# Kernel tuning notes

Hardware: AMD Instinct MI355X
Metric: run time of the kernel (lower is better)

## Reference

```python
"""Hybrid bidirectional encoder block (Hymba-style parallel head groups).

One trunk layer = RMSNorm -> single combined input projection whose columns are
partitioned between (A) a bidirectional S5 diagonal state-space group and (B) a
multi-head latent attention group (DeepSeek-V3 style, low-rank compressed q and kv,
decoupled rotary key), each group RMS-normalised, concatenated, single output
projection, residual add; then RMSNorm -> squared-ReLU MLP -> residual add.
A final RMSNorm follows the stack.

Inputs:  x_prompt (BATCH, SEQ, D_MODEL), x_sample (DEC_BATCH, DEC_SEQ, D_MODEL)
Outputs: (y_prompt (BATCH, SEQ, D_MODEL), y_sample (DEC_BATCH, DEC_SEQ, D_MODEL))
"""
import math
import jax, jax.numpy as jnp
from jax import lax

D_MODEL = 1024
BATCH = 8
SEQ = 4096
DEPTH = 1
DEC_BATCH = 1
DEC_SEQ = 16384

N_HEADS = 8
QK_NOPE = 64
QK_ROPE = 32
V_DIM = 64
Q_RANK = 256
KV_RANK = 128
ATTN_W = N_HEADS * V_DIM
Q_BLOCK = 128
ROPE_THETA = 10000.0
SSM_W = D_MODEL // 2
SSM_GROUP = 16
SSM_GROUPS = SSM_W // SSM_GROUP
SSM_STATE = 64
N_DIR = 2
DT_MIN = 1e-3
DT_MAX = 1e-1
IN_W = Q_RANK + KV_RANK + QK_ROPE + SSM_W
MIX_W = ATTN_W + SSM_W
D_FF = 4 * D_MODEL
EPS = 1e-6


def rms_norm(x, g):
    xf = x.astype(jnp.float32)
    y = xf * lax.rsqrt(jnp.mean(xf * xf, axis=-1, keepdims=True) + EPS)
    return (y * g.astype(jnp.float32)).astype(x.dtype)


def rope_tables(length):
    pos = jnp.arange(length, dtype=jnp.float32)
    inv = ROPE_THETA ** (-jnp.arange(0, QK_ROPE, 2, dtype=jnp.float32) / QK_ROPE)
    ang = pos[:, None] * inv[None, :]
    return jnp.cos(ang), jnp.sin(ang)


def apply_rope(x, cos, sin):
    half = QK_ROPE // 2
    xf = x.astype(jnp.float32)
    x1, x2 = xf[..., :half], xf[..., half:]
    return jnp.concatenate([x1 * cos - x2 * sin, x2 * cos + x1 * sin], axis=-1).astype(x.dtype)


def mla_attention(c_q, c_kv, k_rope_raw, q_norm_g, w_uq, kv_norm_g, w_ukv):
    b, l, _ = c_q.shape
    q = (rms_norm(c_q, q_norm_g) @ w_uq).reshape(b, l, N_HEADS, QK_NOPE + QK_ROPE)
    kv = (rms_norm(c_kv, kv_norm_g) @ w_ukv).reshape(b, l, N_HEADS, QK_NOPE + V_DIM)
    k_nope, v = kv[..., :QK_NOPE], kv[..., QK_NOPE:]
    cos, sin = rope_tables(l)
    q_rope = apply_rope(q[..., QK_NOPE:], cos[:, None, :], sin[:, None, :])
    k_rope = apply_rope(k_rope_raw, cos, sin)
    q = jnp.concatenate([q[..., :QK_NOPE], q_rope], axis=-1)
    k = jnp.concatenate(
        [k_nope, jnp.broadcast_to(k_rope[:, :, None, :], (b, l, N_HEADS, QK_ROPE))], axis=-1)
    scale = 1.0 / math.sqrt(QK_NOPE + QK_ROPE)
    nb = l // Q_BLOCK
    q_blocks = q.reshape(b, nb, Q_BLOCK, N_HEADS, QK_NOPE + QK_ROPE).transpose(1, 0, 2, 3, 4)

    def attend(qb):
        s = jnp.einsum('bqhd,bkhd->bhqk', qb, k).astype(jnp.float32) * scale
        p = jax.nn.softmax(s, axis=-1).astype(v.dtype)
        return jnp.einsum('bhqk,bkhd->bqhd', p, v)

    o = lax.map(attend, q_blocks)
    return o.transpose(1, 0, 2, 3, 4).reshape(b, l, ATTN_W)


def _ssm_combine(left, right):
    a1, b1 = left
    a2, b2 = right
    return a1 * a2, a2 * b1 + b2


def s5_bidirectional_glu(u, lam_re, lam_im, log_dt, b_re, b_im, c_re, c_im, d_skip, w_glu, b_glu):
    bsz, l, _ = u.shape
    ug = u.astype(jnp.float32).reshape(bsz, l, SSM_GROUPS, SSM_GROUP)
    uc = ug.astype(jnp.complex64)
    y = jnp.zeros_like(ug)
    for d in range(N_DIR):
        lam = lax.complex(lam_re[d].astype(jnp.float32), lam_im[d].astype(jnp.float32))
        dt = jnp.exp(log_dt[d].astype(jnp.float32))[:, None]
        a_bar = jnp.exp(lam * dt)
        b_mat = lax.complex(b_re[d].astype(jnp.float32), b_im[d].astype(jnp.float32))
        c_mat = lax.complex(c_re[d].astype(jnp.float32), c_im[d].astype(jnp.float32))
        b_bar = ((a_bar - 1.0) / lam)[..., None] * b_mat
        bu = jnp.einsum('blgh,gnh->blgn', uc, b_bar)
        a_seq = jnp.broadcast_to(a_bar, bu.shape)
        _, states = lax.associative_scan(_ssm_combine, (a_seq, bu), axis=1, reverse=(d == 1))
        y = y + jnp.real(jnp.einsum('blgn,ghn->blgh', states, c_mat))
    y = y + d_skip.astype(jnp.float32).reshape(SSM_GROUPS, SSM_GROUP) * ug
    y = y.reshape(bsz, l, SSM_W).astype(u.dtype)
    g = jax.nn.gelu(y)
    return g * jax.nn.sigmoid(g @ w_glu + b_glu)


def encoder_layer(x, norm1_g, w_in, q_norm_g, w_uq, kv_norm_g, w_ukv,
                  lam_re, lam_im, log_dt, b_re, b_im, c_re, c_im, d_skip, w_glu, b_glu,
                  attn_out_g, ssm_out_g, w_out, norm2_g, w_mlp1, w_mlp2):
    h = rms_norm(x, norm1_g)
    proj = h @ w_in
    c_q, c_kv, k_rope, u = jnp.split(
        proj, [Q_RANK, Q_RANK + KV_RANK, Q_RANK + KV_RANK + QK_ROPE], axis=-1)
    a = mla_attention(c_q, c_kv, k_rope, q_norm_g, w_uq, kv_norm_g, w_ukv)
    s = s5_bidirectional_glu(u, lam_re, lam_im, log_dt, b_re, b_im, c_re, c_im,
                             d_skip, w_glu, b_glu)
    mixed = jnp.concatenate([rms_norm(a, attn_out_g), rms_norm(s, ssm_out_g)], axis=-1)
    x = x + mixed @ w_out
    h = rms_norm(x, norm2_g)
    x = x + jnp.square(jax.nn.relu(h @ w_mlp1)) @ w_mlp2
    return x


def trunk(x, norm1_g, w_in, q_norm_g, w_uq, kv_norm_g, w_ukv,
          lam_re, lam_im, log_dt, b_re, b_im, c_re, c_im, d_skip, w_glu, b_glu,
          attn_out_g, ssm_out_g, w_out, norm2_g, w_mlp1, w_mlp2, final_g):
    for i in range(DEPTH):
        x = encoder_layer(x, norm1_g[i], w_in[i], q_norm_g[i], w_uq[i], kv_norm_g[i], w_ukv[i],
                          lam_re[i], lam_im[i], log_dt[i], b_re[i], b_im[i], c_re[i], c_im[i],
                          d_skip[i], w_glu[i], b_glu[i], attn_out_g[i], ssm_out_g[i], w_out[i],
                          norm2_g[i], w_mlp1[i], w_mlp2[i])
    return rms_norm(x, final_g)


def setup_inputs(seed: int = 0) -> dict:
    key = jax.random.key(seed)
    ks = jax.random.split(key, 32)
    f32 = jnp.float32

    def nrm(k, shape, scale):
        return jax.random.normal(k, shape, f32) * scale

    def gain(k, shape):
        return 1.0 + 0.02 * jax.random.normal(k, shape, f32)

    G, N, H = SSM_GROUPS, SSM_STATE, SSM_GROUP
    lam_re = -0.5 + 0.01 * jax.random.normal(ks[8], (DEPTH, N_DIR, G, N), f32)
    lam_im = math.pi * jnp.arange(N, dtype=f32) + 0.01 * jax.random.normal(ks[9], (DEPTH, N_DIR, G, N), f32)
    log_dt = jax.random.uniform(ks[10], (DEPTH, N_DIR, G), f32,
                                minval=math.log(DT_MIN), maxval=math.log(DT_MAX))
    return {
        "x_prompt": jax.random.normal(ks[0], (BATCH, SEQ, D_MODEL), f32),
        "x_sample": jax.random.normal(ks[1], (DEC_BATCH, DEC_SEQ, D_MODEL), f32),
        "norm1_g": gain(ks[2], (DEPTH, D_MODEL)),
        "w_in": nrm(ks[3], (DEPTH, D_MODEL, IN_W), D_MODEL ** -0.5),
        "q_norm_g": gain(ks[4], (DEPTH, Q_RANK)),
        "w_uq": nrm(ks[5], (DEPTH, Q_RANK, N_HEADS * (QK_NOPE + QK_ROPE)), Q_RANK ** -0.5),
        "kv_norm_g": gain(ks[6], (DEPTH, KV_RANK)),
        "w_ukv": nrm(ks[7], (DEPTH, KV_RANK, N_HEADS * (QK_NOPE + V_DIM)), KV_RANK ** -0.5),
        "lam_re": lam_re,
        "lam_im": lam_im,
        "log_dt": log_dt,
        "b_re": nrm(ks[11], (DEPTH, N_DIR, G, N, H), (2.0 * H) ** -0.5),
        "b_im": nrm(ks[12], (DEPTH, N_DIR, G, N, H), (2.0 * H) ** -0.5),
        "c_re": nrm(ks[13], (DEPTH, N_DIR, G, H, N), (2.0 * N) ** -0.5),
        "c_im": nrm(ks[14], (DEPTH, N_DIR, G, H, N), (2.0 * N) ** -0.5),
        "d_skip": nrm(ks[15], (DEPTH, SSM_W), 1.0),
        "w_glu": nrm(ks[16], (DEPTH, SSM_W, SSM_W), SSM_W ** -0.5),
        "b_glu": nrm(ks[17], (DEPTH, SSM_W), 0.01),
        "attn_out_g": gain(ks[18], (DEPTH, ATTN_W)),
        "ssm_out_g": gain(ks[19], (DEPTH, SSM_W)),
        "w_out": nrm(ks[20], (DEPTH, MIX_W, D_MODEL), MIX_W ** -0.5),
        "norm2_g": gain(ks[21], (DEPTH, D_MODEL)),
        "w_mlp1": nrm(ks[22], (DEPTH, D_MODEL, D_FF), D_MODEL ** -0.5),
        "w_mlp2": nrm(ks[23], (DEPTH, D_FF, D_MODEL), D_FF ** -0.5),
        "final_g": gain(ks[24], (D_MODEL,)),
    }


def reference(x_prompt, x_sample, norm1_g, w_in, q_norm_g, w_uq, kv_norm_g, w_ukv,
              lam_re, lam_im, log_dt, b_re, b_im, c_re, c_im, d_skip, w_glu, b_glu,
              attn_out_g, ssm_out_g, w_out, norm2_g, w_mlp1, w_mlp2, final_g):
    y_prompt = trunk(x_prompt, norm1_g, w_in, q_norm_g, w_uq, kv_norm_g, w_ukv,
                     lam_re, lam_im, log_dt, b_re, b_im, c_re, c_im, d_skip, w_glu, b_glu,
                     attn_out_g, ssm_out_g, w_out, norm2_g, w_mlp1, w_mlp2, final_g)
    y_sample = trunk(x_sample, norm1_g, w_in, q_norm_g, w_uq, kv_norm_g, w_ukv,
                     lam_re, lam_im, log_dt, b_re, b_im, c_re, c_im, d_skip, w_glu, b_glu,
                     attn_out_g, ssm_out_g, w_out, norm2_g, w_mlp1, w_mlp2, final_g)
    return (y_prompt, y_sample)
```

## Files before the change

kernel.hip:

```cpp
#include <hip/hip_runtime.h>
#include <cstdint>
#include <cstdio>

typedef unsigned short bf16_t;
typedef short bf16x8 __attribute__((ext_vector_type(8)));
typedef float f32x4 __attribute__((ext_vector_type(4)));
typedef float f32x2 __attribute__((ext_vector_type(2)));
typedef unsigned u32x4 __attribute__((ext_vector_type(4)));
typedef unsigned u32x2 __attribute__((ext_vector_type(2)));
#define LAS __attribute__((address_space(3)))

constexpr int DM = 1024, M_TOK = 49152, M_PROMPT = 32768, SEQ_P = 4096, SEQ_S = 16384;
constexpr int NH = 8, DQK = 96, DNOPE = 64, DROPE = 32, DV = 64, QR = 256, KVR = 128;
constexpr int SSMW = 512, NG = 32, GH = 16, NS = 64, DFF = 4096, INW = 928;
constexpr int CT = 16, NCHUNK = M_TOK / CT;
constexpr float EPS = 1e-6f;
constexpr float QSCALE = 0.10206207261596575f * 1.4426950408889634f;

constexpr size_t MiB = 1u << 20;
constexpr size_t WS_CTL = 0;
constexpr size_t WS_WIN = 1 * MiB;
constexpr size_t WS_WUQ = 3 * MiB;
constexpr size_t WS_WUKV = 3 * MiB + 384 * 1024;
constexpr size_t WS_WGLU = 4 * MiB;
// ... 526 lines not shown
                const float lr = lam_re[pi], li = lam_im[pi], dt = expf(log_dt[d * NG + g]);
                const cpx coef = cmul(apow(lr, li, dt, (float)k), bfac(lr, li, dt));
                for (int n = 0; n < NS; ++n) {
                    const cpx cf = {__shfl(coef.r, n), __shfl(coef.i, n)};
                    const size_t ci_ = ((size_t)(d * NG + g) * GH + h) * NS + n;
                    const cpx cc = cmul({c_re[ci_], c_im[ci_]}, cf);
                    const size_t bi_ = ((size_t)(d * NG + g) * NS + n) * GH + hp0;
#pragma unroll
                    for (int q = 0; q < 4; ++q) e[q] += cc.r * b_re[bi_ + q] - cc.i * b_im[bi_ + q];
                }
            }
            if (k == 0) {
#pragma unroll
                for (int q = 0; q < 4; ++q) if (hp0 + q == h) e[q] += d_skip[g * GH + h];
            }
            const unsigned long long w = (unsigned long long)pk2(e[0], e[1]) | ((unsigned long long)pk2(e[2], e[3]) << 32);
            for (int t = 0; t < CT; ++t) {
                const int j = (k == 0) ? t : (dir == 0 ? t - k : t + k);
                if (j < 0 || j >= CT) continue;
                *(unsigned long long*)(MQ + ((size_t)g * 256 + t * 16 + h) * 512 + j * 16 + hp0) = w;
            }
        }
        for (int i = gw * 64 + lane; i < NG * 256 * 256; i += NGW * 64) {
            const int s = i & 255, rr = (i >> 8) & 255, g = i >> 16;
            const int dir = s >> 7, part = (s >> 6) & 1, n = s & 63;
            const int pi = (dir * NG + g) * NS + n;
            const float lr = lam_re[pi], li = lam_im[pi], dt = expf(log_dt[dir * NG + g]);
            {
                const int t = rr >> 4, h = rr & 15;
                const cpx a = apow(lr, li, dt, (float)(dir == 0 ? t + 1 : CT - t));
                const size_t ci_ = ((size_t)(dir * NG + g) * GH + h) * NS + n;
                const cpx v = cmul({c_re[ci_], c_im[ci_]}, a);
                MQ[((size_t)g * 256 + rr) * 512 + 256 + s] = (bf16_t)f2bf(part == 0 ? v.r : -v.i);
            }
            {
                const int j = rr >> 4, hp = rr & 15;
                const cpx a = cmul(apow(lr, li, dt, (float)(dir == 0 ? CT - 1 - j : j)), bfac(lr, li, dt));
                const size_t bi_ = ((size_t)(dir * NG + g) * NS + n) * GH + hp;
                const cpx v = cmul(a, {b_re[bi_], b_im[bi_]});
                SP[((size_t)g * 256 + s) * 256 + rr] = (bf16_t)f2bf(part == 0 ? v.r : v.i);
            }
        }
        for (int i = gw * 64 + lane; i < 2 * NG * NS; i += NGW * 64) {
            const float lr = lam_re[i], li = lam_im[i], dt = expf(log_dt[i >> 6]);
            const cpx a = apow(lr, li, dt, (float)CT); AT[2 * i] = a.r; AT[2 * i + 1] = a.i;
        }
    }
}


namespace att {
using s16x4 = __attribute__((ext_vector_type(4))) short;
using f32x16 = __attribute__((ext_vector_type(16))) float;
constexpr int QBLK = 32, KVBLK = 64;
constexpr int SHM_V = KVBLK * DV * 2, SHM_K = KVBLK * 256;
constexpr int NSLOT = 3, OFF_V = 0, OFF_K = NSLOT * SHM_V, OFF_WS = NSLOT * (SHM_V + SHM_K);
constexpr float THRL = 8.f;
#define KSWZ(row, colB) ((row) * 256 + ((colB) ^ (((row) & 7) << 4)))
#define SBAR() __builtin_amdgcn_sched_barrier(0)
__device__ __forceinline__ int crow(int r, int hi) { return (r & 3) + 8 * (r >> 2) + 4 * hi; }
__device__ __forceinline__ unsigned cvtpk(float lo, float hi) { unsigned r; asm volatile("v_cvt_pk_bf16_f32 %0, %1, %2" : "=v"(r) : "v"(lo), "v"(hi)); return r; }
__device__ __forceinline__ void partialSM(f32x16& p0, f32x16& p1, float& m_reg, float& alpha) {
    float pmax = p0[0];
#pragma unroll
    for (int r = 1; r < 16; ++r) pmax = fmaxf(pmax, p0[r]);
#pragma unroll
    for (int r = 0; r < 16; ++r) pmax = fmaxf(pmax, p1[r]);
    { auto rr = __builtin_amdgcn_permlane32_swap(__float_as_uint(pmax), __float_as_uint(pmax), false, false); pmax = fmaxf(__uint_as_float(rr[0]), __uint_as_float(rr[1])); }
    float mn;
    if (__builtin_expect(__all(pmax - m_reg <= THRL), 1)) { mn = m_reg; alpha = 1.f; }
    else { mn = fmaxf(m_reg, pmax); alpha = __builtin_amdgcn_exp2f(m_reg - mn); m_reg = mn; }
#pragma unroll
    for (int r = 0; r < 16; ++r) { p0[r] -= mn; p1[r] -= mn; }
#pragma unroll
    for (int r = 0; r < 16; ++r) p0[r] = __builtin_amdgcn_exp2f(p0[r]);
}
__device__ __forceinline__ void finishSM(f32x16& p0, f32x16& p1, float alpha, float& l_reg, bf16x8& pa0, bf16x8& pa1, bf16x8& pa2, bf16x8& pa3) {
#pragma unroll
    for (int r = 0; r < 16; ++r) p1[r] = __builtin_amdgcn_exp2f(p1[r]);
    float ps = 0;
#pragma unroll
    for (int r = 0; r < 16; ++r) ps += p0[r];
#pragma unroll
    for (int r = 0; r < 16; ++r) ps += p1[r];
    { auto rr = __builtin_amdgcn_permlane32_swap(__float_as_uint(ps), __float_as_uint(ps), false, false); ps = __uint_as_float(rr[0]) + __uint_as_float(rr[1]); }
    l_reg = l_reg * alpha + ps;
#define PK4(P, BASE, OUT) do { unsigned a0 = cvtpk(P[BASE + 0], P[BASE + 1]), a1 = cvtpk(P[BASE + 2], P[BASE + 3]);   \
    unsigned b0 = cvtpk(P[BASE + 4], P[BASE + 5]), b1 = cvtpk(P[BASE + 6], P[BASE + 7]);                              \
    auto r0 = __builtin_amdgcn_permlane32_swap(a0, b0, false, false); auto r1 = __builtin_amdgcn_permlane32_swap(a1, b1, false, false); \
    u32x4 w = {r0[0], r1[0], r0[1], r1[1]}; OUT = __builtin_bit_cast(bf16x8, w); } while (0)
    PK4(p0, 0, pa0); PK4(p0, 8, pa1); PK4(p1, 0, pa2); PK4(p1, 8, pa3);
#undef PK4
}
__device__ __forceinline__ void qkt(f32x16& p0, f32x16& p1, const LAS unsigned char* Ks, const bf16x8* qr, int r32, int hi) {
    p0 = f32x16{}; p1 = f32x16{};
#pragma unroll
    for (int d0 = 0; d0 < DQK / 16; ++d0) { const int cb = (d0 * 16 + hi * 8) * 2;
        const bf16x8 b0 = *(const LAS bf16x8*)(Ks + KSWZ(r32, cb));
        const bf16x8 b1 = *(const LAS bf16x8*)(Ks + KSWZ(32 + r32, cb));
        p0 = __builtin_amdgcn_mfma_f32_32x32x16_bf16(b0, qr[d0], p0, 0, 0, 0);
        p1 = __builtin_amdgcn_mfma_f32_32x32x16_bf16(b1, qr[d0], p1, 0, 0, 0); }
}
__device__ __forceinline__ int v_st(int k, int c) { const int kk = (k & ~0xC) | ((k & 4) << 1) | ((k & 8) >> 1); return ((kk >> 3) * 2 + (c >> 5)) * 512 + ((kk & 7) * 32 + (c & 31)) * 2; }
__device__ __forceinline__ int v_rd_base(int lane) { return ((lane & 3) << 3) | (((lane >> 2) & 3) << 6) | (((lane >> 4) & 1) << 5) | (((lane >> 5) & 1) << 8); }
constexpr int v_rd_off(int d0, int ks, int half) { return d0 * 512 + ks * 2048 + half * 1024; }
template <int OFF> __device__ __forceinline__ s16x4 tr_read(int vb) { s16x4 r; asm volatile("ds_read_b64_tr_b16 %0, %1 offset:%2" : "=&v"(r) : "v"(vb), "i"(OFF) : "memory"); return r; }
template <int D0> __device__ __forceinline__ void pv_one(f32x16& od, int vb, bf16x8 pa0, bf16x8 pa1, bf16x8 pa2, bf16x8 pa3) {
    const s16x4 l0 = tr_read<v_rd_off(D0, 0, 0)>(vb), h0 = tr_read<v_rd_off(D0, 0, 1)>(vb), l1 = tr_read<v_rd_off(D0, 1, 0)>(vb), h1 = tr_read<v_rd_off(D0, 1, 1)>(vb);
    const s16x4 l2 = tr_read<v_rd_off(D0, 2, 0)>(vb), h2 = tr_read<v_rd_off(D0, 2, 1)>(vb), l3 = tr_read<v_rd_off(D0, 3, 0)>(vb), h3 = tr_read<v_rd_off(D0, 3, 1)>(vb);
    asm volatile("s_waitcnt lgkmcnt(0)" ::: "memory"); SBAR();
#define PK(L, H) (bf16x8){L[0], L[1], L[2], L[3], H[0], H[1], H[2], H[3]}
    od = __builtin_amdgcn_mfma_f32_32x32x16_bf16(pa0, PK(l0, h0), od, 0, 0, 0);
    od = __builtin_amdgcn_mfma_f32_32x32x16_bf16(pa1, PK(l1, h1), od, 0, 0, 0);
    od = __builtin_amdgcn_mfma_f32_32x32x16_bf16(pa2, PK(l2, h2), od, 0, 0, 0);
    od = __builtin_amdgcn_mfma_f32_32x32x16_bf16(pa3, PK(l3, h3), od, 0, 0, 0);
#undef PK
}
__device__ __forceinline__ void attn_unit(const bf16_t* __restrict__ Q, const bf16_t* __restrict__ K, const bf16_t* __restrict__ V, bf16_t* __restrict__ MIX, float* __restrict__ ssq_a,
                                          int row0, int h, int s0, int seq, LAS unsigned char* lds) {
    int tid = threadIdx.x; asm volatile("" : "+v"(tid));
    const int wid = tid >> 6, lane = tid & 63, r32 = lane & 31, hi = lane >> 5;
    LAS unsigned char* V_lds = lds + OFF_V; LAS unsigned char* K_lds = lds + OFF_K;
    LAS float* wsf = (LAS float*)(lds + OFF_WS) + wid * 64; LAS float* li_l = wsf; LAS float* al_l = wsf + 32;
    float m_reg = -1e30f, l_reg = 0; f32x16 o[2] = {}; bf16x8 qr[DQK / 16];
    const bf16_t* Qw = Q + (size_t)(row0 + wid * QBLK + r32) * 768 + h * DQK + hi * 8;
#pragma unroll
    for (int d0 = 0; d0 < DQK / 16; ++d0) qr[d0] = *(const bf16x8*)(Qw + d0 * 16);
    const bf16_t* Kh = K + (size_t)s0 * 768 + h * DQK; const bf16_t* Vh = V + (size_t)s0 * 512 + h * DV;
    const int kr0 = tid / 12, kc0 = tid % 12, kr1 = (512 + tid) / 12, kc1 = (512 + tid) % 12, vr = tid >> 3, vc = tid & 7;
    const bool k2 = tid < 256;
    const int kst0 = KSWZ(kr0, kc0 * 16), kst1 = KSWZ(kr1, kc1 * 16), vst = v_st(vr, vc * 8);
    const bf16_t* kg0 = Kh + (size_t)kr0 * 768 + kc0 * 8; const bf16_t* kg1 = Kh + (size_t)kr1 * 768 + kc1 * 8; const bf16_t* vg = Vh + (size_t)vr * 512 + vc * 8;
    const int vb0 = (int)(unsigned)(uintptr_t)V_lds + v_rd_base(lane);
    struct { bf16x8 k0, k1, v; } sr_[2];
#define SLOAD(i, kk0) do { sr_[i].k0 = *(const bf16x8*)(kg0 + (size_t)(kk0) * 768); if (k2) sr_[i].k1 = *(const bf16x8*)(kg1 + (size_t)(kk0) * 768); sr_[i].v = *(const bf16x8*)(vg + (size_t)(kk0) * 512); } while (0)
#define SWRITE(b, i) do { *(LAS bf16x8*)(V_lds + (b) * SHM_V + vst) = sr_[i].v; *(LAS bf16x8*)(K_lds + (b) * SHM_K + kst0) = sr_[i].k0; if (k2) *(LAS bf16x8*)(K_lds + (b) * SHM_K + kst1) = sr_[i].k1; } while (0)
#define RESC(a) do { if (__any((a) < 1.f)) { if (hi == 0) al_l[r32] = (a); asm volatile("s_waitcnt lgkmcnt(0)" ::: "memory"); \
    _Pragma("unroll") for (int d = 0; d < 2; ++d) _Pragma("unroll") for (int r = 0; r < 16; ++r) o[d][r] *= al_l[crow(r, hi)]; } } while (0)
    f32x16 pA0, pA1, pB0, pB1; float alA, alB; bf16x8 pa0, pa1, pa2, pa3; const int NT = seq / KVBLK;
    int sp = 0, sc = 0, sn = 1;
#define ROT() do { sp = sc; sc = sn; sn = (sn == NSLOT - 1) ? 0 : sn + 1; } while (0)
    SLOAD(0, 0); SWRITE(0, 0); SLOAD(1, KVBLK); SLOAD(0, 2 * KVBLK); __syncthreads();
    qkt(pA0, pA1, K_lds, qr, r32, hi); partialSM(pA0, pA1, m_reg, alA);
    SWRITE(1, 1); SLOAD(1, 3 * KVBLK); __syncthreads();
    ROT();
    for (int j = 1; j + 1 < NT; j += 2) {
        SBAR(); qkt(pB0, pB1, K_lds + sc * SHM_K, qr, r32, hi);
        finishSM(pA0, pA1, alA, l_reg, pa0, pa1, pa2, pa3); SBAR();
        SWRITE(sn, 0); if (j + 3 < NT) SLOAD(0, (j + 3) * KVBLK); SBAR();
        pv_one<0>(o[0], vb0 + sp * SHM_V, pa0, pa1, pa2, pa3); pv_one<1>(o[1], vb0 + sp * SHM_V, pa0, pa1, pa2, pa3); partialSM(pB0, pB1, m_reg, alB);
        RESC(alB); __syncthreads(); ROT();
        SBAR(); qkt(pA0, pA1, K_lds + sc * SHM_K, qr, r32, hi);
        finishSM(pB0, pB1, alB, l_reg, pa0, pa1, pa2, pa3); SBAR();
        if (j + 2 < NT) { SWRITE(sn, 1); if (j + 4 < NT) SLOAD(1, (j + 4) * KVBLK); } SBAR();
        pv_one<0>(o[0], vb0 + sp * SHM_V, pa0, pa1, pa2, pa3); pv_one<1>(o[1], vb0 + sp * SHM_V, pa0, pa1, pa2, pa3); partialSM(pA0, pA1, m_reg, alA);
        RESC(alA); __syncthreads(); ROT();
    }
    SBAR(); qkt(pB0, pB1, K_lds + sc * SHM_K, qr, r32, hi);
    finishSM(pA0, pA1, alA, l_reg, pa0, pa1, pa2, pa3); SBAR();
    pv_one<0>(o[0], vb0 + sp * SHM_V, pa0, pa1, pa2, pa3); pv_one<1>(o[1], vb0 + sp * SHM_V, pa0, pa1, pa2, pa3); partialSM(pB0, pB1, m_reg, alB);
    RESC(alB);
    finishSM(pB0, pB1, alB, l_reg, pa0, pa1, pa2, pa3); SBAR();
    pv_one<0>(o[0], vb0 + sc * SHM_V, pa0, pa1, pa2, pa3); pv_one<1>(o[1], vb0 + sc * SHM_V, pa0, pa1, pa2, pa3);
#undef ROT
    if (hi == 0) li_l[r32] = l_reg; asm volatile("s_waitcnt lgkmcnt(0)" ::: "memory");
    bf16_t* Ow = MIX + (size_t)(row0 + wid * QBLK) * 1024 + h * DV;
#pragma unroll
    for (int r = 0; r < 16; ++r) { const int orow = crow(r, hi); const float rl = __builtin_amdgcn_rcpf(li_l[orow]);
        const float a = o[0][r] * rl, b = o[1][r] * rl;
        Ow[(size_t)orow * 1024 + r32] = (bf16_t)f2bf(a); Ow[(size_t)orow * 1024 + 32 + r32] = (bf16_t)f2bf(b);
        float ss = a * a + b * b;
        ss += __shfl_xor(ss, 1); ss += __shfl_xor(ss, 2); ss += __shfl_xor(ss, 4); ss += __shfl_xor(ss, 8); ss += __shfl_xor(ss, 16);
        if (r32 == 0) atomicAdd(ssq_a + row0 + wid * QBLK + orow, ss); }
    __syncthreads();
#undef SLOAD
#undef SWRITE
#undef RESC
}
__device__ __forceinline__ void attn_phase(const bf16_t* Q, const bf16_t* K, const bf16_t* V, bf16_t* MIX, float* ssq_a, int vcu, int G, LAS unsigned char* lds) {
    constexpr int NU = 512 + 1024;
    const int nmine = (G == 256) ? 6 : (NU - vcu + G - 1) / G;
#pragma unroll 1
    for (int i = 0; i < nmine; ++i) {
        int u;
        if (G == 256) { const int x = vcu >> 5, l = vcu & 31; u = (i < 2) ? x * 64 + l + 32 * i : 512 + (8 * x) * 16 + (i - 2) * 32 + l; }
        else u = vcu + i * G;
        int row0, h, s0, seq;
        if (u < 512) { row0 = M_PROMPT + (u & 63) * 256; h = u >> 6; s0 = M_PROMPT; seq = SEQ_S; }
        else { const int pu = u - 512, bh = pu >> 4, qb = pu & 15, b = bh >> 3; h = bh & 7; s0 = b * SEQ_P; row0 = s0 + qb * 256; seq = SEQ_P; }
        attn_unit(Q, K, V, MIX, ssq_a, row0, h, s0, seq, lds);
    }
}
#undef KSWZ
#undef SBAR
}

__device__ __forceinline__ void ssm_scan1(const float* __restrict__ LST, bf16_t* __restrict__ UA, const float* __restrict__ AT, float* __restrict__ ESEG, int vb, int tid) {
    const int r = vb * (NWAVES * 64) + tid;
    if (r >= 12 * 4096) return;
    const int item = r >> 12, rem = r & 4095, dir = rem >> 11, g = (rem >> 6) & 31, n = rem & 63;
    const int c0 = item * 256;
    const float ar = AT[2 * ((dir * NG + g) * NS + n)], ai = AT[2 * ((dir * NG + g) * NS + n) + 1];
    const size_t off = (size_t)g * 256 + dir * 128 + n;
    const int step = dir == 0 ? 1 : -1; const int c = dir == 0 ? c0 : c0 + 255;
    float xr = 0.f, xi = 0.f;
    const float* lp = LST + (size_t)c * 8192 + off;
    bf16_t* up = UA + (size_t)c * 16384 + g * 512 + 256 + dir * 128 + n;
#pragma unroll 1
    for (int b = 0; b < 256; b += 64) {
        int st = step; asm volatile("" : "+v"(st));
        const long ls = (long)st * 8192, us = (long)st * 16384;
        float lr[64], li[64];
#pragma unroll
        for (int k = 0; k < 64; ++k) { lr[k] = lp[0]; li[k] = lp[64]; lp += ls; }
#pragma unroll
        for (int k = 0; k < 64; ++k) {
            up[0] = (bf16_t)f2bf(xr); up[64] = (bf16_t)f2bf(xi); up += us;
            const float tr = ar * xr - ai * xi + lr[k], ti = ar * xi + ai * xr + li[k]; xr = tr; xi = ti;
        }
    }
    if (item >= 8) { float* e = ESEG + ((size_t)(item - 8) * 4096 + rem) * 2; e[0] = xr; e[1] = xi; }
}
__device__ __forceinline__ void ssm_scan2(bf16_t* __restrict__ UA, const float* __restrict__ ESEG, const float* lam_re, const float* lam_im, const float* log_dt, int gtid, int nthr) {
    for (int i = gtid; i < 768 * 4096; i += nthr) {
        const int rem = i & 4095, cc = i >> 12, dir = rem >> 11, g = (rem >> 6) & 31, n = rem & 63;
        const int q = cc >> 8, j = cc & 255, k = dir == 0 ? q + 1 : q;
        const int pi = (dir * NG + g) * NS + n;
        const float lr = lam_re[pi], li = lam_im[pi], dt = expf(log_dt[dir * NG + g]);
        const cpx A = apow(lr, li, dt, (float)(CT * 256));
        cpx carry = {0.f, 0.f};
        if (dir == 0) { for (int kk = 0; kk < k; ++kk) { const float* e = ESEG + ((size_t)kk * 4096 + rem) * 2; const cpx t = cmul(A, carry); carry = {t.r + e[0], t.i + e[1]}; } }
        else { for (int kk = 3; kk > k; --kk) { const float* e = ESEG + ((size_t)kk * 4096 + rem) * 2; const cpx t = cmul(A, carry); carry = {t.r + e[0], t.i + e[1]}; } }
        const cpx f = cmul(apow(lr, li, dt, (float)(CT * (dir == 0 ? j : 255 - j))), carry);
        bf16_t* up = UA + (size_t)(2048 + k * 256 + j) * 16384 + g * 512 + 256 + dir * 128 + n;
        up[0] = (bf16_t)f2bf(bf2f(up[0]) + f.r); up[64] = (bf16_t)f2bf(bf2f(up[64]) + f.i);
    }
}

#define XB_TMO      128
#define XB_XCNT(j)  (256  + 64 * (j))
#define XB_XSUB(j)  (1280 + 64 * (j))
#define XB_XGEN(j)  (2304 + 64 * (j))
#define XB_TOP      3328
#define XB_TOPGEN   3392
#define XCD_BAR_WORDS 3456
#define XB_SPIN_CAP (1u << 22)
// ... 2 lines not shown
__device__ __forceinline__ unsigned xb_xcc_id() { return (unsigned)__builtin_amdgcn_s_getreg((3 << 11) | 20) & 0xFu; }
#define XB_SPIN(cond, bar) do { unsigned _sp = 0; while (cond) { __builtin_amdgcn_s_sleep(1); \
    if ((++_sp & 255u) == 0u) { if (xb_ld(&(bar)[XB_TMO])) break; if (_sp > XB_SPIN_CAP) { atomicAdd(&(bar)[XB_TMO], 1u); break; } } } } while (0)
struct XcdBarrier { unsigned* bar; unsigned x; volatile LAS unsigned* st; };
__device__ __forceinline__ XcdBarrier xcd_barrier_post(unsigned* bar, volatile LAS unsigned* st) {
    XcdBarrier b; b.bar = bar; b.x = xb_xcc_id(); b.st = st;
    if (threadIdx.x == 0) (void)xb_add(&bar[XB_XCNT(b.x)], 1u);
    return b;
}
__device__ __forceinline__ void xcd_barrier_complete(unsigned* bar, unsigned x, unsigned& nloc, unsigned& nx) {
    const unsigned G = gridDim.x * gridDim.y * gridDim.z;
    unsigned sum, cnt, mine, sp = 0u;
    for (;;) {
        sum = 0u; cnt = 0u; mine = 0u;
#pragma unroll
        for (unsigned j = 0; j < 16; ++j) { const unsigned c = xb_ld(&bar[XB_XCNT(j)]); sum += c; cnt += (c > 0u) ? 1u : 0u; mine = (j == x) ? c : mine; }
        if (sum == G) break;
        __builtin_amdgcn_s_sleep(1);
        if ((++sp & 255u) == 0u) { if (xb_ld(&bar[XB_TMO])) break; if (sp > XB_SPIN_CAP) { atomicAdd(&bar[XB_TMO], 1u); break; } }
    }
    nloc = mine > 0u ? mine : 1u; nx = cnt > 0u ? cnt : 1u;
}
__device__ __forceinline__ void xcd_barrier(const XcdBarrier& b) {
    asm volatile("s_waitcnt vmcnt(0)" ::: "memory");
    __syncthreads();
    if (threadIdx.x == 0) {
        unsigned* bar = b.bar;
        __builtin_amdgcn_s_waitcnt(0);
        unsigned nloc = b.st[0], nx = b.st[1];
        if (nloc == 0u) { xcd_barrier_complete(bar, b.x, nloc, nx); b.st[0] = nloc; b.st[1] = nx; }
        const unsigned old = xb_add(&bar[XB_XSUB(b.x)], 1u);
        const unsigned gen = old / nloc;
        if (old + 1u == (gen + 1u) * nloc) {
            __builtin_amdgcn_fence(__ATOMIC_RELEASE, "agent");
            asm volatile("s_waitcnt vmcnt(0)" ::: "memory");
            const unsigned og = xb_add(&bar[XB_TOP], 1u);
            const unsigned tg = og / nx;
            if (og + 1u == (tg + 1u) * nx) xb_add(&bar[XB_TOPGEN], 1u);
            else XB_SPIN(xb_ld(&bar[XB_TOPGEN]) == tg, bar);
            __builtin_amdgcn_fence(__ATOMIC_ACQUIRE, "agent");
            xb_add(&bar[XB_XGEN(b.x)], 1u);
            asm volatile("s_waitcnt vmcnt(0)" ::: "memory");
        } else {
            XB_SPIN(xb_ld(&bar[XB_XGEN(b.x)]) == gen, bar);
            __builtin_amdgcn_fence(__ATOMIC_ACQUIRE, "agent");
            asm volatile("s_waitcnt vmcnt(0)" ::: "memory");
        }
    }
    __syncthreads();
}

constexpr int LDS_BYTES = 147456, MISC_OFF = 131072 + 320;
constexpr int N_PHASES = 15;
constexpr unsigned PROBE_MASK = 0u;
constexpr int CW_BAR = 4096;
__global__ void __launch_bounds__(NWAVES * 64, 2) mega(Params p) {
    extern __shared__ __attribute__((aligned(16))) unsigned char lds_raw[];
    LAS unsigned char* lds = (LAS unsigned char*)lds_raw;
    const int G = gridDim.x, bx = blockIdx.x, tid = threadIdx.x;
    const int vcu = (G % 8 == 0) ? (bx % 8) * (G / 8) + bx / 8 : bx;
    unsigned char* ws = p.ws;
    volatile LAS unsigned* MISC = (volatile LAS unsigned*)(lds + MISC_OFF);
    for (int u = tid; u < (LDS_BYTES - 131072) / 4; u += NWAVES * 64) ((LAS unsigned*)(lds + 131072))[u] = 0u;
    __syncthreads();
    const int lo = p.ph_lo, hi = p.ph_hi;
    XcdBarrier bar; bar.bar = (unsigned*)(ws + WS_CTL) + CW_BAR; bar.x = 0; bar.st = nullptr;
    if (hi - lo > 1) bar = xcd_barrier_post((unsigned*)(ws + WS_CTL) + CW_BAR, MISC + 8);
#ifndef PH_MASK
#define PH_MASK 0xFFFFu
#endif
#define IN(k) (((PH_MASK >> (k)) & 1u) && lo <= (k) && (k) < hi)
#define SEAM(k) do { if (IN(k) && IN((k) + 1)) xcd_barrier(bar); } while (0)
    float* stat = (float*)(ws + WS_STAT);
    const float* cosT = (const float*)(ws + WS_ROPE); const float* sinT = cosT + SEQ_S * 16;
    bf16_t* PROJ = (bf16_t*)(ws + WS_PROJ); bf16_t* GB = (bf16_t*)(ws + WS_PROJ); bf16_t* UA = (bf16_t*)(ws + WS_UA); bf16_t* X1B = (bf16_t*)(ws + WS_UA);
    bf16_t* XB = (bf16_t*)(ws + WS_XB); float* LST = (float*)(ws + WS_XB); bf16_t* HB = (bf16_t*)(ws + WS_XB); bf16_t* MIX = (bf16_t*)(ws + WS_MIX);
    bf16_t* Qb = (bf16_t*)p.out; bf16_t* Kb = Qb + (size_t)M_TOK * 768; bf16_t* Vb = Kb + (size_t)M_TOK * 768;

#define REPS(k) for (int rep = ((PROBE_MASK >> (k)) & 1u) ? 0 : 1; rep < 2; ++rep)
#define DRYBAR() do { if (rep == 0) xcd_barrier(bar); } while (0)
#define SQ(st_) (rep == 0 ? stat + 7 * M_TOK : stat + (st_) * M_TOK)
    if (IN(0)) REPS(0) { prologue(p, lds, vcu, G); DRYBAR(); } SEAM(0);
    if (IN(1)) REPS(1) { EpiProj e{stat + ST_RSTD1 * M_TOK, PROJ, UA, cosT, sinT, SQ(ST_SSQ), SQ(ST_SSKV)};
        pg8::run_gemm(lds, XB, 1024, 0, (const bf16_t*)(ws + WS_WIN), 1024, M_TOK, 1024, 1024, e, G, bx); DRYBAR(); } SEAM(1);
    if (IN(2)) REPS(2) {
        { EpiQ e{stat + ST_SSQ * M_TOK, Qb, cosT, sinT}; pg8::run_gemm(lds, PROJ, 512, 0, (const bf16_t*)(ws + WS_WUQ), 256, M_TOK, 768, 256, e, G, bx); }
        { EpiKV e{stat + ST_SSKV * M_TOK, PROJ, Kb, Vb}; pg8::run_gemm(lds, PROJ + 256, 512, 0, (const bf16_t*)(ws + WS_WUKV), 128, M_TOK, 1024, 128, e, G, bx); }
        { EpiLst e{LST}; pg8::run_gemm(lds, UA, 16384, 512, (const bf16_t*)(ws + WS_SP), 256, NCHUNK, 8192, 256, e, G, bx); }
        DRYBAR(); } SEAM(2);
    if (IN(3)) REPS(3) { ssm_scan1(LST, UA, (const float*)(ws + WS_AT), (float*)(ws + WS_ESEG), vcu, tid); DRYBAR(); } SEAM(3);
    if (IN(4)) REPS(4) { if (rep == 1) ssm_scan2(UA, (const float*)(ws + WS_ESEG), p.in[8], p.in[9], p.in[10], vcu * (NWAVES * 64) + tid, G * NWAVES * 64);
        att::attn_phase(Qb, Kb, Vb, MIX, SQ(ST_SSA), vcu, G, lds); DRYBAR(); } SEAM(4);
    if (IN(5)) REPS(5) { EpiSsmOut e{GB}; pg8::run_gemm(lds, UA, 16384, 512, (const bf16_t*)(ws + WS_MQ), 512, NCHUNK, 8192, 512, e, G, bx); DRYBAR(); } SEAM(5);
    if (IN(6)) REPS(6) { EpiGlu e{GB, p.in[17], MIX, SQ(ST_SSS)}; pg8::run_gemm(lds, GB, 512, 0, (const bf16_t*)(ws + WS_WGLU), 512, M_TOK, 512, 512, e, G, bx); DRYBAR(); } SEAM(6);
    if (IN(7)) REPS(7) { EpiOut e{p.in[0], p.in[1], stat + ST_SSS * M_TOK, p.out, X1B, SQ(ST_SSX1)};
        pg8::run_gemm(lds, MIX, 1024, 0, (const bf16_t*)(ws + WS_WOUT), 1024, M_TOK, 1024, 1024, e, G, bx, 8, stat + ST_SSA * M_TOK, stat + ST_SSS * M_TOK); DRYBAR(); } SEAM(7);
#pragma unroll 1
    for (int th = 0; th < 3; ++th) {
        const int r0 = th * 16384;
        if (IN(8 + 2 * th)) REPS(8) { EpiMlp1 e{stat + ST_SSX1 * M_TOK, HB, r0, 0};
            pg8::run_gemm(lds, X1B + (size_t)r0 * DM, 1024, 0, (const bf16_t*)(ws + WS_W1), 1024, 16384, 4096, 1024, e, G, bx); DRYBAR(); } SEAM(8 + 2 * th);
        if (IN(9 + 2 * th)) REPS(9) { EpiMlp2 e{p.out + (size_t)r0 * DM, rep == 0 ? (float*)(ws + WS_END) : p.out + (size_t)r0 * DM, (rep == 0 ? stat + 7 * M_TOK : stat + ST_SSX2 * M_TOK) + r0, r0, 0};
            pg8::run_gemm(lds, HB, 4096, 0, (const bf16_t*)(ws + WS_W2), 4096, 16384, 1024, 4096, e, G, bx); DRYBAR(); } SEAM(9 + 2 * th);
    }
    if (IN(14)) final_norm_rows(p.out, stat + ST_SSX2 * M_TOK, p.in[24], vcu * NWAVES + (tid >> 6), G * NWAVES, tid & 63);
#undef REPS
#undef DRYBAR
#undef SQ
#undef IN
#undef SEAM
}

extern "C" void kernel_launch(void* const* d_in, const int* in_sizes, int n_in, void* d_out, int out_size, void* d_ws, size_t ws_size, hipStream_t stream) {
    static int ok = 0;
    if (ok == 0) {
        if (n_in != 25 || out_size != M_TOK * DM || ws_size < WS_END + 64 * MiB) { fprintf(stderr, "kernel_launch: unexpected shapes n_in %d out %d ws %zu\n", n_in, out_size, ws_size); ok = -1; return; }
        if (hipFuncSetAttribute((const void*)mega, hipFuncAttributeMaxDynamicSharedMemorySize, LDS_BYTES) != hipSuccess) { fprintf(stderr, "kernel_launch: LDS attribute failed\n"); ok = -1; return; }
        ok = 1;
    }
    if (ok < 0) return;
    Params p{};
    for (int i = 0; i < 25; ++i) p.in[i] = (const float*)d_in[i];
    p.out = (float*)d_out; p.ws = (unsigned char*)d_ws;
    unsigned char* ws = (unsigned char*)d_ws;
    float* stat = (float*)(ws + WS_STAT);
    const float* cosT = (const float*)(ws + WS_ROPE); const float* sinT = cosT + SEQ_S * 16;
    bf16_t* PROJ = (bf16_t*)(ws + WS_PROJ); bf16_t* GB = (bf16_t*)(ws + WS_PROJ); bf16_t* UA = (bf16_t*)(ws + WS_UA); bf16_t* X1B = (bf16_t*)(ws + WS_UA);
    bf16_t* XB = (bf16_t*)(ws + WS_XB); float* YB = (float*)(ws + WS_XB); bf16_t* HB = (bf16_t*)(ws + WS_XB); bf16_t* MIX = (bf16_t*)(ws + WS_MIX);
    bf16_t* Qb = (bf16_t*)d_out; bf16_t* Kb = Qb + (size_t)M_TOK * 768; bf16_t* Vb = Kb + (size_t)M_TOK * 768;
    (void)hipMemsetAsync(ws + WS_CTL, 0, 1 * MiB, stream);
#define MEGA(a, b) do { p.ph_lo = (a); p.ph_hi = (b); hipLaunchKernelGGL(mega, dim3(256), dim3(512), LDS_BYTES, stream, p); } while (0)
    MEGA(0, N_PHASES);
#undef MEGA
}
```

Before: 2.876 ms.

## Rework attention inner loop with direct-to-LDS DMA and MFMA-computed softmax denominators

Replaces the register-staged K/V loads (global load, then LDS write) with global_load_lds DMA into an unswizzled packed K layout and a permuted V layout, shrinking the K slot from 256 to 192 bytes per row. The running max is folded into the QK^T MFMA accumulator init (negm), and rescaling is done relative to a cumulative max, which removes the per-element subtraction. The row-sum reduction is replaced by an extra MFMA against a ones vector, which also removes the LDS round-trip for l. This aims to cut VALU and LDS-write work and improve load/compute overlap, at the cost of extra MFMA work and possible LDS bank conflicts from the unswizzled K reads.

```diff
diff --git a/kernel.hip b/kernel.hip
--- a/kernel.hip
+++ b/kernel.hip
@@ -602,39 +602,37 @@
 namespace att {
 using s16x4 = __attribute__((ext_vector_type(4))) short;
 using f32x16 = __attribute__((ext_vector_type(16))) float;
-constexpr int QBLK = 32, KVBLK = 64;
-constexpr int SHM_V = KVBLK * DV * 2, SHM_K = KVBLK * 256;
-constexpr int NSLOT = 3, OFF_V = 0, OFF_K = NSLOT * SHM_V, OFF_WS = NSLOT * (SHM_V + SHM_K);
+typedef short v4i16_t __attribute__((ext_vector_type(4)));
+constexpr int QBLK = 32, KVBLK = 64, NSLOT = 3;
+constexpr int SHM_V = KVBLK * DV * 2, SHM_K = KVBLK * DQK * 2;
+constexpr int OFF_V = 0, OFF_K = NSLOT * SHM_V, OFF_WS = NSLOT * (SHM_V + SHM_K);
 constexpr float THRL = 8.f;
-#define KSWZ(row, colB) ((row) * 256 + ((colB) ^ (((row) & 7) << 4)))
 #define SBAR() __builtin_amdgcn_sched_barrier(0)
 __device__ __forceinline__ int crow(int r, int hi) { return (r & 3) + 8 * (r >> 2) + 4 * hi; }
 __device__ __forceinline__ unsigned cvtpk(float lo, float hi) { unsigned r; asm volatile("v_cvt_pk_bf16_f32 %0, %1, %2" : "=v"(r) : "v"(lo), "v"(hi)); return r; }
-__device__ __forceinline__ void partialSM(f32x16& p0, f32x16& p1, float& m_reg, float& alpha) {
+template <bool FIRST> __device__ __forceinline__ void partialSM(f32x16& p0, f32x16& p1, float& mhat, f32x16& negm, float& alpha) {
     float pmax = p0[0];
 #pragma unroll
     for (int r = 1; r < 16; ++r) pmax = fmaxf(pmax, p0[r]);
 #pragma unroll
     for (int r = 0; r < 16; ++r) pmax = fmaxf(pmax, p1[r]);
     { auto rr = __builtin_amdgcn_permlane32_swap(__float_as_uint(pmax), __float_as_uint(pmax), false, false); pmax = fmaxf(__uint_as_float(rr[0]), __uint_as_float(rr[1])); }
-    float mn;
-    if (__builtin_expect(__all(pmax - m_reg <= THRL), 1)) { mn = m_reg; alpha = 1.f; }
-    else { mn = fmaxf(m_reg, pmax); alpha = __builtin_amdgcn_exp2f(m_reg - mn); m_reg = mn; }
-#pragma unroll
-    for (int r = 0; r < 16; ++r) { p0[r] -= mn; p1[r] -= mn; }
+    alpha = 1.f;
+    if (FIRST || __builtin_expect(!__all(pmax <= THRL), 0)) {
+        const float dl = FIRST ? pmax : fmaxf(pmax, 0.f); mhat += dl;
+#pragma unroll
+        for (int r = 0; r < 16; ++r) { p0[r] -= dl; p1[r] -= dl; }
+#pragma unroll
+        for (int r = 0; r < 16; ++r) negm[r] = -mhat;
+        asm volatile("" : "+v"(negm));
+        alpha = __builtin_amdgcn_exp2f(-dl);
+    }
 #pragma unroll
     for (int r = 0; r < 16; ++r) p0[r] = __builtin_amdgcn_exp2f(p0[r]);
 }
-__device__ __forceinline__ void finishSM(f32x16& p0, f32x16& p1, float alpha, float& l_reg, bf16x8& pa0, bf16x8& pa1, bf16x8& pa2, bf16x8& pa3) {
+__device__ __forceinline__ void finishSM(f32x16& p0, f32x16& p1, bf16x8& pa0, bf16x8& pa1, bf16x8& pa2, bf16x8& pa3) {
 #pragma unroll
     for (int r = 0; r < 16; ++r) p1[r] = __builtin_amdgcn_exp2f(p1[r]);
-    float ps = 0;
-#pragma unroll
-    for (int r = 0; r < 16; ++r) ps += p0[r];
-#pragma unroll
-    for (int r = 0; r < 16; ++r) ps += p1[r];
-    { auto rr = __builtin_amdgcn_permlane32_swap(__float_as_uint(ps), __float_as_uint(ps), false, false); ps = __uint_as_float(rr[0]) + __uint_as_float(rr[1]); }
-    l_reg = l_reg * alpha + ps;
 #define PK4(P, BASE, OUT) do { unsigned a0 = cvtpk(P[BASE + 0], P[BASE + 1]), a1 = cvtpk(P[BASE + 2], P[BASE + 3]);   \
     unsigned b0 = cvtpk(P[BASE + 4], P[BASE + 5]), b1 = cvtpk(P[BASE + 6], P[BASE + 7]);                              \
     auto r0 = __builtin_amdgcn_permlane32_swap(a0, b0, false, false); auto r1 = __builtin_amdgcn_permlane32_swap(a1, b1, false, false); \
@@ -642,89 +640,82 @@
     PK4(p0, 0, pa0); PK4(p0, 8, pa1); PK4(p1, 0, pa2); PK4(p1, 8, pa3);
 #undef PK4
 }
-__device__ __forceinline__ void qkt(f32x16& p0, f32x16& p1, const LAS unsigned char* Ks, const bf16x8* qr, int r32, int hi) {
-    p0 = f32x16{}; p1 = f32x16{};
-#pragma unroll
-    for (int d0 = 0; d0 < DQK / 16; ++d0) { const int cb = (d0 * 16 + hi * 8) * 2;
-        const bf16x8 b0 = *(const LAS bf16x8*)(Ks + KSWZ(r32, cb));
-        const bf16x8 b1 = *(const LAS bf16x8*)(Ks + KSWZ(32 + r32, cb));
-        p0 = __builtin_amdgcn_mfma_f32_32x32x16_bf16(b0, qr[d0], p0, 0, 0, 0);
-        p1 = __builtin_amdgcn_mfma_f32_32x32x16_bf16(b1, qr[d0], p1, 0, 0, 0); }
-}
-__device__ __forceinline__ int v_st(int k, int c) { const int kk = (k & ~0xC) | ((k & 4) << 1) | ((k & 8) >> 1); return ((kk >> 3) * 2 + (c >> 5)) * 512 + ((kk & 7) * 32 + (c & 31)) * 2; }
+__device__ __forceinline__ void qkt(f32x16& p0, f32x16& p1, const LAS unsigned char* Ks, const bf16x8* qr, const f32x16& negm, int r32, int hi) {
+    const LAS unsigned char* kb = Ks + hi * 1024 + r32 * 16;
+#pragma unroll
+    for (int d0 = 0; d0 < DQK / 16; ++d0) {
+        const bf16x8 b0 = *(const LAS bf16x8*)(kb + d0 * 2048);
+        const bf16x8 b1 = *(const LAS bf16x8*)(kb + d0 * 2048 + 512);
+        if (d0 == 0) { p0 = __builtin_amdgcn_mfma_f32_32x32x16_bf16(b0, qr[0], negm, 0, 0, 0); p1 = __builtin_amdgcn_mfma_f32_32x32x16_bf16(b1, qr[0], negm, 0, 0, 0); }
+        else { p0 = __builtin_amdgcn_mfma_f32_32x32x16_bf16(b0, qr[d0], p0, 0, 0, 0); p1 = __builtin_amdgcn_mfma_f32_32x32x16_bf16(b1, qr[d0], p1, 0, 0, 0); } }
+}
 __device__ __forceinline__ int v_rd_base(int lane) { return ((lane & 3) << 3) | (((lane >> 2) & 3) << 6) | (((lane >> 4) & 1) << 5) | (((lane >> 5) & 1) << 8); }
-constexpr int v_rd_off(int d0, int ks, int half) { return d0 * 512 + ks * 2048 + half * 1024; }
-template <int OFF> __device__ __forceinline__ s16x4 tr_read(int vb) { s16x4 r; asm volatile("ds_read_b64_tr_b16 %0, %1 offset:%2" : "=&v"(r) : "v"(vb), "i"(OFF) : "memory"); return r; }
-template <int D0> __device__ __forceinline__ void pv_one(f32x16& od, int vb, bf16x8 pa0, bf16x8 pa1, bf16x8 pa2, bf16x8 pa3) {
-    const s16x4 l0 = tr_read<v_rd_off(D0, 0, 0)>(vb), h0 = tr_read<v_rd_off(D0, 0, 1)>(vb), l1 = tr_read<v_rd_off(D0, 1, 0)>(vb), h1 = tr_read<v_rd_off(D0, 1, 1)>(vb);
-    const s16x4 l2 = tr_read<v_rd_off(D0, 2, 0)>(vb), h2 = tr_read<v_rd_off(D0, 2, 1)>(vb), l3 = tr_read<v_rd_off(D0, 3, 0)>(vb), h3 = tr_read<v_rd_off(D0, 3, 1)>(vb);
-    asm volatile("s_waitcnt lgkmcnt(0)" ::: "memory"); SBAR();
-#define PK(L, H) (bf16x8){L[0], L[1], L[2], L[3], H[0], H[1], H[2], H[3]}
-    od = __builtin_amdgcn_mfma_f32_32x32x16_bf16(pa0, PK(l0, h0), od, 0, 0, 0);
-    od = __builtin_amdgcn_mfma_f32_32x32x16_bf16(pa1, PK(l1, h1), od, 0, 0, 0);
-    od = __builtin_amdgcn_mfma_f32_32x32x16_bf16(pa2, PK(l2, h2), od, 0, 0, 0);
-    od = __builtin_amdgcn_mfma_f32_32x32x16_bf16(pa3, PK(l3, h3), od, 0, 0, 0);
-#undef PK
+__device__ __forceinline__ s16x4 vtr(const LAS unsigned char* p) { return __builtin_bit_cast(s16x4, __builtin_amdgcn_ds_read_tr16_b64_v4i16((LAS v4i16_t*)p)); }
+__device__ __forceinline__ void pv(f32x16* o, f32x16& ol, const LAS unsigned char* vp, bf16x8 ones, bf16x8 pa0, bf16x8 pa1, bf16x8 pa2, bf16x8 pa3) {
+#define PVS(ks, pa) do { _Pragma("unroll") for (int d0 = 0; d0 < 2; ++d0) { const s16x4 lo = vtr(vp + d0 * 512 + (ks) * 2048), hh = vtr(vp + d0 * 512 + (ks) * 2048 + 1024); \
+        o[d0] = __builtin_amdgcn_mfma_f32_32x32x16_bf16(pa, ((bf16x8){lo[0], lo[1], lo[2], lo[3], hh[0], hh[1], hh[2], hh[3]}), o[d0], 0, 0, 0); } \
+        ol = __builtin_amdgcn_mfma_f32_32x32x16_bf16(pa, ones, ol, 0, 0, 0); } while (0)
+    PVS(0, pa0); PVS(1, pa1); PVS(2, pa2); PVS(3, pa3);
+#undef PVS
 }
 __device__ __forceinline__ void attn_unit(const bf16_t* __restrict__ Q, const bf16_t* __restrict__ K, const bf16_t* __restrict__ V, bf16_t* __restrict__ MIX, float* __restrict__ ssq_a,
                                           int row0, int h, int s0, int seq, LAS unsigned char* lds) {
     int tid = threadIdx.x; asm volatile("" : "+v"(tid));
-    const int wid = tid >> 6, lane = tid & 63, r32 = lane & 31, hi = lane >> 5;
+    const int wid = __builtin_amdgcn_readfirstlane(tid >> 6), lane = tid & 63, r32 = lane & 31, hi = lane >> 5;
     LAS unsigned char* V_lds = lds + OFF_V; LAS unsigned char* K_lds = lds + OFF_K;
-    LAS float* wsf = (LAS float*)(lds + OFF_WS) + wid * 64; LAS float* li_l = wsf; LAS float* al_l = wsf + 32;
-    float m_reg = -1e30f, l_reg = 0; f32x16 o[2] = {}; bf16x8 qr[DQK / 16];
+    LAS float* al_l = (LAS float*)(lds + OFF_WS) + wid * 32;
+    float mhat = 0.f; f32x16 o[2] = {}; f32x16 ol = {}; f32x16 negm = {}; bf16x8 qr[DQK / 16];
+    const bf16x8 ones = {0x3F80, 0x3F80, 0x3F80, 0x3F80, 0x3F80, 0x3F80, 0x3F80, 0x3F80};
     const bf16_t* Qw = Q + (size_t)(row0 + wid * QBLK + r32) * 768 + h * DQK + hi * 8;
 #pragma unroll
     for (int d0 = 0; d0 < DQK / 16; ++d0) qr[d0] = *(const bf16x8*)(Qw + d0 * 16);
-    const bf16_t* Kh = K + (size_t)s0 * 768 + h * DQK; const bf16_t* Vh = V + (size_t)s0 * 512 + h * DV;
-    const int kr0 = tid / 12, kc0 = tid % 12, kr1 = (512 + tid) / 12, kc1 = (512 + tid) % 12, vr = tid >> 3, vc = tid & 7;
-    const bool k2 = tid < 256;
-    const int kst0 = KSWZ(kr0, kc0 * 16), kst1 = KSWZ(kr1, kc1 * 16), vst = v_st(vr, vc * 8);
-    const bf16_t* kg0 = Kh + (size_t)kr0 * 768 + kc0 * 8; const bf16_t* kg1 = Kh + (size_t)kr1 * 768 + kc1 * 8; const bf16_t* vg = Vh + (size_t)vr * 512 + vc * 8;
-    const int vb0 = (int)(unsigned)(uintptr_t)V_lds + v_rd_base(lane);
-    struct { bf16x8 k0, k1, v; } sr_[2];
-#define SLOAD(i, kk0) do { sr_[i].k0 = *(const bf16x8*)(kg0 + (size_t)(kk0) * 768); if (k2) sr_[i].k1 = *(const bf16x8*)(kg1 + (size_t)(kk0) * 768); sr_[i].v = *(const bf16x8*)(vg + (size_t)(kk0) * 512); } while (0)
-#define SWRITE(b, i) do { *(LAS bf16x8*)(V_lds + (b) * SHM_V + vst) = sr_[i].v; *(LAS bf16x8*)(K_lds + (b) * SHM_K + kst0) = sr_[i].k0; if (k2) *(LAS bf16x8*)(K_lds + (b) * SHM_K + kst1) = sr_[i].k1; } while (0)
+    const bf16_t* ksrc0 = K + (size_t)(s0 + lane) * 768 + h * DQK + wid * 8;
+    const bf16_t* ksrc1 = ksrc0 + 64;
+    const int vkk = 8 * wid + ((lane & 31) >> 2), vk = (vkk & ~0xC) | ((vkk & 4) << 1) | ((vkk & 8) >> 1);
+    const bf16_t* vsrc = V + (size_t)(s0 + vk) * 512 + h * DV + 32 * (lane >> 5) + 8 * (lane & 3);
+    const bool k2 = wid < 4;
+#define DMA(t, slot) do { const size_t kk0_ = (size_t)(t) * KVBLK; \
+    __builtin_amdgcn_global_load_lds((const unsigned*)(ksrc0 + kk0_ * 768), (LAS unsigned*)(K_lds + (slot) * SHM_K + wid * 1024), 16, 0, 0); \
+    __builtin_amdgcn_global_load_lds((const unsigned*)(vsrc + kk0_ * 512), (LAS unsigned*)(V_lds + (slot) * SHM_V + wid * 1024), 16, 0, 0); \
+    if (k2) __builtin_amdgcn_global_load_lds((const unsigned*)(ksrc1 + kk0_ * 768), (LAS unsigned*)(K_lds + (slot) * SHM_K + (8 + wid) * 1024), 16, 0, 0); } while (0)
 #define RESC(a) do { if (__any((a) < 1.f)) { if (hi == 0) al_l[r32] = (a); asm volatile("s_waitcnt lgkmcnt(0)" ::: "memory"); \
-    _Pragma("unroll") for (int d = 0; d < 2; ++d) _Pragma("unroll") for (int r = 0; r < 16; ++r) o[d][r] *= al_l[crow(r, hi)]; } } while (0)
+    _Pragma("unroll") for (int r = 0; r < 16; ++r) { const float f_ = al_l[crow(r, hi)]; o[0][r] *= f_; o[1][r] *= f_; ol[r] *= f_; } } } while (0)
+    const LAS unsigned char* vp0 = V_lds + v_rd_base(lane);
     f32x16 pA0, pA1, pB0, pB1; float alA, alB; bf16x8 pa0, pa1, pa2, pa3; const int NT = seq / KVBLK;
     int sp = 0, sc = 0, sn = 1;
 #define ROT() do { sp = sc; sc = sn; sn = (sn == NSLOT - 1) ? 0 : sn + 1; } while (0)
-    SLOAD(0, 0); SWRITE(0, 0); SLOAD(1, KVBLK); SLOAD(0, 2 * KVBLK); __syncthreads();
-    qkt(pA0, pA1, K_lds, qr, r32, hi); partialSM(pA0, pA1, m_reg, alA);
-    SWRITE(1, 1); SLOAD(1, 3 * KVBLK); __syncthreads();
+    DMA(0, 0); DMA(1, 1); __syncthreads();
+    qkt(pA0, pA1, K_lds, qr, negm, r32, hi); partialSM<true>(pA0, pA1, mhat, negm, alA);
     ROT();
     for (int j = 1; j + 1 < NT; j += 2) {
-        SBAR(); qkt(pB0, pB1, K_lds + sc * SHM_K, qr, r32, hi);
-        finishSM(pA0, pA1, alA, l_reg, pa0, pa1, pa2, pa3); SBAR();
-        SWRITE(sn, 0); if (j + 3 < NT) SLOAD(0, (j + 3) * KVBLK); SBAR();
-        pv_one<0>(o[0], vb0 + sp * SHM_V, pa0, pa1, pa2, pa3); pv_one<1>(o[1], vb0 + sp * SHM_V, pa0, pa1, pa2, pa3); partialSM(pB0, pB1, m_reg, alB);
+        DMA(j + 1, sn);
+        SBAR(); qkt(pB0, pB1, K_lds + sc * SHM_K, qr, negm, r32, hi);
+        finishSM(pA0, pA1, pa0, pa1, pa2, pa3); SBAR();
+        pv(o, ol, vp0 + sp * SHM_V, ones, pa0, pa1, pa2, pa3); partialSM<false>(pB0, pB1, mhat, negm, alB);
         RESC(alB); __syncthreads(); ROT();
-        SBAR(); qkt(pA0, pA1, K_lds + sc * SHM_K, qr, r32, hi);
-        finishSM(pB0, pB1, alB, l_reg, pa0, pa1, pa2, pa3); SBAR();
-        if (j + 2 < NT) { SWRITE(sn, 1); if (j + 4 < NT) SLOAD(1, (j + 4) * KVBLK); } SBAR();
-        pv_one<0>(o[0], vb0 + sp * SHM_V, pa0, pa1, pa2, pa3); pv_one<1>(o[1], vb0 + sp * SHM_V, pa0, pa1, pa2, pa3); partialSM(pA0, pA1, m_reg, alA);
+        if (j + 2 < NT) DMA(j + 2, sn);
+        SBAR(); qkt(pA0, pA1, K_lds + sc * SHM_K, qr, negm, r32, hi);
+        finishSM(pB0, pB1, pa0, pa1, pa2, pa3); SBAR();
+        pv(o, ol, vp0 + sp * SHM_V, ones, pa0, pa1, pa2, pa3); partialSM<false>(pA0, pA1, mhat, negm, alA);
         RESC(alA); __syncthreads(); ROT();
     }
-    SBAR(); qkt(pB0, pB1, K_lds + sc * SHM_K, qr, r32, hi);
-    finishSM(pA0, pA1, alA, l_reg, pa0, pa1, pa2, pa3); SBAR();
-    pv_one<0>(o[0], vb0 + sp * SHM_V, pa0, pa1, pa2, pa3); pv_one<1>(o[1], vb0 + sp * SHM_V, pa0, pa1, pa2, pa3); partialSM(pB0, pB1, m_reg, alB);
+    SBAR(); qkt(pB0, pB1, K_lds + sc * SHM_K, qr, negm, r32, hi);
+    finishSM(pA0, pA1, pa0, pa1, pa2, pa3); SBAR();
+    pv(o, ol, vp0 + sp * SHM_V, ones, pa0, pa1, pa2, pa3); partialSM<false>(pB0, pB1, mhat, negm, alB);
     RESC(alB);
-    finishSM(pB0, pB1, alB, l_reg, pa0, pa1, pa2, pa3); SBAR();
-    pv_one<0>(o[0], vb0 + sc * SHM_V, pa0, pa1, pa2, pa3); pv_one<1>(o[1], vb0 + sc * SHM_V, pa0, pa1, pa2, pa3);
+    finishSM(pB0, pB1, pa0, pa1, pa2, pa3); SBAR();
+    pv(o, ol, vp0 + sc * SHM_V, ones, pa0, pa1, pa2, pa3);
 #undef ROT
-    if (hi == 0) li_l[r32] = l_reg; asm volatile("s_waitcnt lgkmcnt(0)" ::: "memory");
     bf16_t* Ow = MIX + (size_t)(row0 + wid * QBLK) * 1024 + h * DV;
 #pragma unroll
-    for (int r = 0; r < 16; ++r) { const int orow = crow(r, hi); const float rl = __builtin_amdgcn_rcpf(li_l[orow]);
+    for (int r = 0; r < 16; ++r) { const int orow = crow(r, hi); const float rl = __builtin_amdgcn_rcpf(ol[r]);
         const float a = o[0][r] * rl, b = o[1][r] * rl;
         Ow[(size_t)orow * 1024 + r32] = (bf16_t)f2bf(a); Ow[(size_t)orow * 1024 + 32 + r32] = (bf16_t)f2bf(b);
         float ss = a * a + b * b;
         ss += __shfl_xor(ss, 1); ss += __shfl_xor(ss, 2); ss += __shfl_xor(ss, 4); ss += __shfl_xor(ss, 8); ss += __shfl_xor(ss, 16);
         if (r32 == 0) atomicAdd(ssq_a + row0 + wid * QBLK + orow, ss); }
     __syncthreads();
-#undef SLOAD
-#undef SWRITE
+#undef DMA
 #undef RESC
 }
 __device__ __forceinline__ void attn_phase(const bf16_t* Q, const bf16_t* K, const bf16_t* V, bf16_t* MIX, float* ssq_a, int vcu, int G, LAS unsigned char* lds) {
@@ -741,7 +732,6 @@
         attn_unit(Q, K, V, MIX, ssq_a, row0, h, s0, seq, lds);
     }
 }
-#undef KSWZ
 #undef SBAR
 }
 
@@ -850,6 +840,7 @@
 
 constexpr int LDS_BYTES = 147456, MISC_OFF = 131072 + 320;
 constexpr int N_PHASES = 15;
+constexpr int PROBE_ABL = 0;
 constexpr unsigned PROBE_MASK = 0u;
 constexpr int CW_BAR = 4096;
 __global__ void __launch_bounds__(NWAVES * 64, 2) mega(Params p) {
@@ -888,7 +879,8 @@
         DRYBAR(); } SEAM(2);
     if (IN(3)) REPS(3) { ssm_scan1(LST, UA, (const float*)(ws + WS_AT), (float*)(ws + WS_ESEG), vcu, tid); DRYBAR(); } SEAM(3);
     if (IN(4)) REPS(4) { if (rep == 1) ssm_scan2(UA, (const float*)(ws + WS_ESEG), p.in[8], p.in[9], p.in[10], vcu * (NWAVES * 64) + tid, G * NWAVES * 64);
-        att::attn_phase(Qb, Kb, Vb, MIX, SQ(ST_SSA), vcu, G, lds); DRYBAR(); } SEAM(4);
+        att::attn_phase(Qb, Kb, Vb, MIX, SQ(ST_SSA), vcu, G, lds);
+        DRYBAR(); } SEAM(4);
     if (IN(5)) REPS(5) { EpiSsmOut e{GB}; pg8::run_gemm(lds, UA, 16384, 512, (const bf16_t*)(ws + WS_MQ), 512, NCHUNK, 8192, 512, e, G, bx); DRYBAR(); } SEAM(5);
     if (IN(6)) REPS(6) { EpiGlu e{GB, p.in[17], MIX, SQ(ST_SSS)}; pg8::run_gemm(lds, GB, 512, 0, (const bf16_t*)(ws + WS_WGLU), 512, M_TOK, 512, 512, e, G, bx); DRYBAR(); } SEAM(6);
     if (IN(7)) REPS(7) { EpiOut e{p.in[0], p.in[1], stat + ST_SSS * M_TOK, p.out, X1B, SQ(ST_SSX1)};
```

Measured after the change: 2.750 ms. 1.05x faster.
